# Performance work log

Hardware: AMD Instinct MI355X
Metric: run time of the kernel (lower is better)

Reference implementation:

```python
import jax
import jax.numpy as jnp
from jax import lax
import numpy as np

D_MODEL = 1024
BATCH = 8
SEQ = 4096
DEPTH = 4

D_A = D_MODEL // 2
A_HEAD_DIM = 128
A_HEADS = D_A // A_HEAD_DIM
A_CHUNK = 64
D_B = D_MODEL // 4
B_BLOCKS = 4
B_BLOCK_DIM = D_B // B_BLOCKS
CONV_WIDTH = 4
LRU_C = 8.0
D_C = D_MODEL // 4
C_GROUPS = 4
C_GROUP_DIM = D_C // C_GROUPS
C_CHUNK = 128

D_MIX = D_A + D_B + D_C
SPLIT_SIZES = (D_A, D_A, D_A, D_A, D_B, D_B, D_C, D_C)
D_IN = sum(SPLIT_SIZES)
D_FF = ((8 * D_MODEL // 3 + 127) // 128) * 128
EPS = 1e-6


def rmsnorm(x, gain):
    x32 = x.astype(jnp.float32)
    y = x32 * lax.rsqrt(jnp.mean(x32 * x32, axis=-1, keepdims=True) + EPS)
    return (y * gain.astype(jnp.float32)).astype(x.dtype)


def group_rmsnorm(x, gain, n_groups):
    shp = x.shape
    x32 = x.astype(jnp.float32).reshape(shp[:-1] + (n_groups, shp[-1] // n_groups))
    y = x32 * lax.rsqrt(jnp.mean(x32 * x32, axis=-1, keepdims=True) + EPS)
    return y.reshape(shp) * gain.astype(jnp.float32)


def swiglu(x, w_gate, w_up, w_down):
    return (jax.nn.silu(x @ w_gate) * (x @ w_up)) @ w_down


def hgrn2(q, f_logit, i, g, lower_bound, norm_gain):
    bsz, seq, _ = q.shape
    n_chunks = seq // A_CHUNK
    f32 = jnp.float32
    q = jax.nn.silu(q.astype(f32))
    lb = lower_bound.astype(f32)
    forget = lb + (1.0 - lb) * jax.nn.sigmoid(f_logit.astype(f32))
    k = 1.0 - forget
    log_f = jnp.log(forget)

    def to_chunks(t):
        return t.reshape(bsz, n_chunks, A_CHUNK, A_HEADS, A_HEAD_DIM).transpose(1, 0, 3, 2, 4)

    qc, kc, vc = to_chunks(q), to_chunks(k), to_chunks(i.astype(f32))
    bc = jnp.cumsum(to_chunks(log_f), axis=3)
    causal = jnp.tril(jnp.ones((A_CHUNK, A_CHUNK), bool))[:, :, None]

    def chunk_step(state, inp):
        q_t, k_t, v_t, b_t = inp
        diff = jnp.where(causal, b_t[:, :, :, None, :] - b_t[:, :, None, :, :], -jnp.inf)
        scores = jnp.einsum('bhtk,bhtsk,bhsk->bhts', q_t, jnp.exp(diff), k_t)
        out = (jnp.einsum('bhts,bhsv->bhtv', scores, v_t)
               + jnp.einsum('bhtk,bhkv->bhtv', q_t * jnp.exp(b_t), state))
        b_end = b_t[:, :, -1:, :]
        state = (jnp.exp(b_end[:, :, 0, :, None]) * state
                 + jnp.einsum('bhsk,bhsv->bhkv', k_t * jnp.exp(b_end - b_t), v_t))
        return state, out

    state0 = jnp.zeros((bsz, A_HEADS, A_HEAD_DIM, A_HEAD_DIM), f32)
    _, o = lax.scan(chunk_step, state0, (qc, kc, vc, bc))
    o = o.transpose(1, 0, 3, 2, 4).reshape(bsz, seq, D_A)
    o = group_rmsnorm(o, norm_gain, A_HEADS) * jax.nn.silu(g.astype(f32))
    return o.astype(g.dtype)


def rglru(xb, gate, conv_w, conv_b, w_a, b_a, w_x, b_x, lam, norm_gain):
    bsz, seq, _ = xb.shape
    f32 = jnp.float32
    xp = jnp.pad(xb, ((0, 0), (CONV_WIDTH - 1, 0), (0, 0)))
    xc = conv_b + xp[:, 0:seq] * conv_w[0]
    for tap in range(1, CONV_WIDTH):
        xc = xc + xp[:, tap:tap + seq] * conv_w[tap]
    xh = xc.reshape(bsz, seq, B_BLOCKS, B_BLOCK_DIM)
    r = jax.nn.sigmoid((jnp.einsum('blhi,hij->blhj', xh, w_a) + b_a).astype(f32)).reshape(bsz, seq, D_B)
    gate_in = jax.nn.sigmoid((jnp.einsum('blhi,hij->blhj', xh, w_x) + b_x).astype(f32)).reshape(bsz, seq, D_B)
    log_a = -LRU_C * r * jax.nn.softplus(-lam.astype(f32))
    a = jnp.exp(log_a)
    mult = jnp.sqrt(-jnp.expm1(2.0 * log_a))
    u = mult * gate_in * xc.astype(f32)

    def combine(left, right):
        return right[0] * left[0], right[0] * left[1] + right[1]

    _, h = lax.associative_scan(combine, (a, u), axis=1)
    y = h * jax.nn.gelu(gate.astype(f32))
    return group_rmsnorm(y, norm_gain, B_BLOCKS).astype(xb.dtype)


def chunked_sgu(u_in, v_in, w_s, b_s, norm_gain):
    bsz, seq, _ = u_in.shape
    n_chunks = seq // C_CHUNK
    f32 = jnp.float32
    u = jax.nn.gelu(u_in.astype(f32))
    v = jax.nn.gelu(v_in.astype(f32)).reshape(bsz, n_chunks, C_CHUNK, C_GROUPS, C_GROUP_DIM)
    mu = jnp.mean(v, axis=-1, keepdims=True)
    var = jnp.mean(jnp.square(v - mu), axis=-1, keepdims=True)
    v = (v - mu) * lax.rsqrt(var + EPS)
    w = w_s.astype(f32) * jnp.tril(jnp.ones((C_CHUNK, C_CHUNK), f32))
    z = jnp.einsum('gts,bnsgc->bntgc', w, v) + b_s.astype(f32).T[:, :, None]
    y = u * z.reshape(bsz, seq, D_C)
    return group_rmsnorm(y, norm_gain, C_GROUPS).astype(u_in.dtype)


def setup_inputs(seed: int = 0) -> dict:
    key = jax.random.key(seed)
    ks = jax.random.split(key, 32)
    f32 = jnp.float32

    def nrm(k, shape, scale):
        return jax.random.normal(k, shape, f32) * scale

    def gain(k, shape):
        return 1.0 + 0.05 * jax.random.normal(k, shape, f32)

    a0 = jax.random.uniform(ks[15], (DEPTH, D_B), f32, 0.9, 0.999)
    lam = jnp.log(a0) - jnp.log1p(-a0)
    return {
        'x': jax.random.normal(ks[0], (BATCH, SEQ, D_MODEL), f32),
        'ffn1_norm': gain(ks[1], (DEPTH, D_MODEL)),
        'ffn1_wg': nrm(ks[2], (DEPTH, D_MODEL, D_FF), D_MODEL ** -0.5),
        'ffn1_wu': nrm(ks[3], (DEPTH, D_MODEL, D_FF), D_MODEL ** -0.5),
        'ffn1_wd': nrm(ks[4], (DEPTH, D_FF, D_MODEL), D_FF ** -0.5),
        'mix_norm': gain(ks[5], (DEPTH, D_MODEL)),
        'w_in': nrm(ks[6], (DEPTH, D_MODEL, D_IN), D_MODEL ** -0.5),
        'hgrn_lb_logits': nrm(ks[7], (DEPTH, D_A), 0.5),
        'hgrn_norm': gain(ks[8], (DEPTH, D_A)),
        'conv_w': nrm(ks[9], (DEPTH, CONV_WIDTH, D_B), CONV_WIDTH ** -0.5),
        'conv_b': nrm(ks[10], (DEPTH, D_B), 0.02),
        'lru_wa': nrm(ks[11], (DEPTH, B_BLOCKS, B_BLOCK_DIM, B_BLOCK_DIM), B_BLOCK_DIM ** -0.5),
        'lru_ba': nrm(ks[12], (DEPTH, B_BLOCKS, B_BLOCK_DIM), 0.02),
        'lru_wx': nrm(ks[13], (DEPTH, B_BLOCKS, B_BLOCK_DIM, B_BLOCK_DIM), B_BLOCK_DIM ** -0.5),
        'lru_bx': nrm(ks[14], (DEPTH, B_BLOCKS, B_BLOCK_DIM), 0.02),
        'lru_lambda': lam,
        'lru_norm': gain(ks[16], (DEPTH, D_B)),
        'sgu_w': nrm(ks[17], (DEPTH, C_GROUPS, C_CHUNK, C_CHUNK), C_CHUNK ** -0.5),
        'sgu_b': gain(ks[18], (DEPTH, C_GROUPS, C_CHUNK)),
        'sgu_norm': gain(ks[19], (DEPTH, D_C)),
        'w_out': nrm(ks[20], (DEPTH, D_MIX, D_MODEL), D_MIX ** -0.5),
        'ffn2_norm': gain(ks[21], (DEPTH, D_MODEL)),
        'ffn2_wg': nrm(ks[22], (DEPTH, D_MODEL, D_FF), D_MODEL ** -0.5),
        'ffn2_wu': nrm(ks[23], (DEPTH, D_MODEL, D_FF), D_MODEL ** -0.5),
        'ffn2_wd': nrm(ks[24], (DEPTH, D_FF, D_MODEL), D_FF ** -0.5),
        'final_norm': gain(ks[25], (D_MODEL,)),
    }


def reference(x, ffn1_norm, ffn1_wg, ffn1_wu, ffn1_wd, mix_norm, w_in, hgrn_lb_logits, hgrn_norm,
              conv_w, conv_b, lru_wa, lru_ba, lru_wx, lru_bx, lru_lambda, lru_norm,
              sgu_w, sgu_b, sgu_norm, w_out, ffn2_norm, ffn2_wg, ffn2_wu, ffn2_wd, final_norm):
    lb_soft = jax.nn.softmax(hgrn_lb_logits.astype(jnp.float32), axis=0)
    lower_bounds = jnp.cumsum(lb_soft, axis=0) - lb_soft[0]
    split_points = [int(p) for p in np.cumsum(SPLIT_SIZES)[:-1]]
    h = x
    for layer in range(DEPTH):
        h = h + 0.5 * swiglu(rmsnorm(h, ffn1_norm[layer]), ffn1_wg[layer], ffn1_wu[layer], ffn1_wd[layer])
        z = rmsnorm(h, mix_norm[layer]) @ w_in[layer]
        q, f_logit, i, g, xb, gate, u, v = jnp.split(z, split_points, axis=-1)
        out_a = hgrn2(q, f_logit, i, g, lower_bounds[layer], hgrn_norm[layer])
        out_b = rglru(xb, gate, conv_w[layer], conv_b[layer], lru_wa[layer], lru_ba[layer],
                      lru_wx[layer], lru_bx[layer], lru_lambda[layer], lru_norm[layer])
        out_c = chunked_sgu(u, v, sgu_w[layer], sgu_b[layer], sgu_norm[layer])
        h = h + jnp.concatenate([out_a, out_b, out_c], axis=-1) @ w_out[layer]
        h = h + 0.5 * swiglu(rmsnorm(h, ffn2_norm[layer]), ffn2_wg[layer], ffn2_wu[layer], ffn2_wd[layer])
    return rmsnorm(h, final_norm)
```

## Files before the change

kernel.hip:

```cpp
#include <hip/hip_runtime.h>
#include <hip/hip_cooperative_groups.h>
#include <cstdio>
#include <cstdint>
namespace cg = cooperative_groups;
namespace pg8 {
#define PG8_LAS __attribute__((address_space(3)))
typedef unsigned short bf16_t;
typedef short bf16x8 __attribute__((ext_vector_type(8)));
typedef float f32x4 __attribute__((ext_vector_type(4)));
typedef unsigned u32x4 __attribute__((ext_vector_type(4)));
constexpr int BM = 256, BK = 64, HALF = 128, HTB = HALF * BK * 2  , STAGE_BYTES = 8 * HTB, NXCD = 8, WGM = 8;

__host__ __device__ __forceinline__ int lds_byte(int r, int c) { const int st = (r >> 4) * 2 + (c >> 5), rr = r & 15, cc = c & 31, ob = rr * 64 + cc * 2; return st * 1024 + (ob ^ (((ob >> 9) & 1) << 5)); }
__host__ __device__ __forceinline__ void stage_rc(int b, int& R, int& C) { const int st = b / 1024, sb = b % 1024, swz = sb ^ (((sb >> 9) & 1) << 5); R = (st >> 1) * 16 + swz / 64; C = (st & 1) * 32 + (swz % 64) / 2; }
__host__ __device__ __forceinline__ int perm32(int rho) { const int n = rho >> 4, i = rho & 15; return 8 * (i >> 2) + 4 * n + (i & 3); }

struct Unit { int pm, pn; };
struct Gemm { const bf16_t* A; const bf16_t* Bt; int M, N, K; };

struct StaticOrder {
    int nM, nN, nwg, G, c;
    __host__ __device__ void init(int M, int N, int G_, int c_) { nM = M / BM; nN = N / BM; nwg = nM * nN; G = G_; c = c_; }
    __host__ __device__ bool next(int i, Unit& u) const {
        const long L = (long)i * G + c; if (L >= nwg) return false;
// ... 177 lines not shown
#undef PG8_SCHED
}
}

#define LAS __attribute__((address_space(3)))
typedef unsigned short bf16;
typedef short bf16x8 __attribute__((ext_vector_type(8)));
typedef float f32x4 __attribute__((ext_vector_type(4)));
typedef unsigned u32x4 __attribute__((ext_vector_type(4)));
typedef unsigned u32x2 __attribute__((ext_vector_type(2)));
using pg8::cvt_pk_bf16;
using pg8::fsigmoid;

#ifndef HG_SCALE
#define HG_SCALE 1.0f
#endif
#ifndef LR_SCALE
#define LR_SCALE 1.0f
#endif
#ifndef SG_SCALE
#define SG_SCALE 1.0f
#endif
#ifndef GEMM_MASK
#define GEMM_MASK 0
#endif
constexpr int NWAVES = 8, NTHREADS = 512;
constexpr int DEPTH = 4, BATCH = 8, SEQ = 4096, D = 1024, T = BATCH * SEQ, FF = 2816, DIN = 3072;
constexpr float EPS = 1e-6f;
constexpr int LDS_BYTES = 147456;
constexpr int ZQ = 0, ZF = 512, ZI = 1024, ZG = 1536, ZX = 2048, ZGATE = 2304, ZU = 2560, ZV = 2816;
constexpr size_t MiB = 1u << 20;
constexpr size_t W_GU = (size_t)2 * FF * D * 2, W_D = (size_t)D * FF * 2, W_IN = (size_t)DIN * D * 2, W_OUT = (size_t)D * D * 2;
constexpr size_t OFF_GU1 = 0, OFF_D1 = OFF_GU1 + W_GU, OFF_IN = OFF_D1 + W_D, OFF_OUT = OFF_IN + W_IN, OFF_GU2 = OFF_OUT + W_OUT, OFF_D2 = OFF_GU2 + W_GU, W_LAYER = OFF_D2 + W_D;
constexpr size_t WS_W = 1 * MiB, WS_XN = WS_W + DEPTH * W_LAYER, WS_Z = WS_XN + (size_t)T * D * 2, WS_HS = WS_Z + (size_t)T * DIN * 2, WS_HD = WS_HS + (size_t)256 * 65536, WS_LE = WS_HD + 256 * 512, WS_LH = WS_LE + 256 * 512, WS_LP = WS_LH + (size_t)T * 256 * 4, WS_END = WS_LP + (size_t)T * 256 * 4;

struct Args { const float* in[26]; float* out; unsigned char* ws; };
typedef const Args __attribute__((address_space(4))) CArgs;
enum { I_X = 0, I_F1N, I_F1G, I_F1U, I_F1D, I_MIXN, I_WIN, I_LB, I_HN, I_CW, I_CB, I_WA, I_BA, I_WX, I_BX, I_LAM, I_LN, I_SW, I_SB, I_SN, I_WOUT, I_F2N, I_F2G, I_F2U, I_F2D, I_FN };

__device__ __forceinline__ float bf2f(unsigned short h) { return __uint_as_float((unsigned)h << 16); }
__device__ __forceinline__ unsigned short f2bf(float f) { return (unsigned short)(cvt_pk_bf16(f, 0.f) & 0xffffu); }
__device__ __forceinline__ float gelu_t(float x) { return x * fsigmoid(1.5957691216f * (x + 0.044715f * x * x * x)); }
__device__ __forceinline__ float silu_f(float x) { return x * fsigmoid(x); }
__device__ __forceinline__ float wave_sum(float v) {
#pragma unroll
    for (int o = 1; o < 64; o <<= 1) v += __shfl_xor(v, o);
    return v;
}
#define BLOCK_SYNC() do { asm volatile("s_waitcnt lgkmcnt(0)" ::: "memory"); __builtin_amdgcn_s_barrier(); asm volatile("" ::: "memory"); } while (0)
__device__ __forceinline__ int opaque_tid() { int t = threadIdx.x; asm volatile("" : "+v"(t)); return t; }

__device__ __forceinline__ void transpose_item(const float* W, int K, int N, bf16* WT, int k0, int n0, int drow0, LAS float* scr, int lane) {
#pragma unroll 8
    for (int i = 0; i < 32; ++i) { const int kk = 2 * i + (lane >> 5); scr[kk * 33 + (lane & 31)] = W[(size_t)(k0 + kk) * N + n0 + (lane & 31)]; }
    asm volatile("s_waitcnt lgkmcnt(0)" ::: "memory");
    const int c = lane & 7;
#pragma unroll
    for (int j = 0; j < 4; ++j) { const int n = (lane >> 3) + 8 * j; const LAS float* s = scr + (8 * c) * 33 + n;
        u32x4 o; o.x = cvt_pk_bf16(s[0 * 33], s[1 * 33]); o.y = cvt_pk_bf16(s[2 * 33], s[3 * 33]); o.z = cvt_pk_bf16(s[4 * 33], s[5 * 33]); o.w = cvt_pk_bf16(s[6 * 33], s[7 * 33]);
        *(u32x4*)(WT + (size_t)(drow0 + n) * K + k0 + 8 * c) = o; }
    asm volatile("s_waitcnt lgkmcnt(0)" ::: "memory");
}
__device__ __forceinline__ void convert_weights(CArgs& a, LAS unsigned char* lds, int gw, int NGW, int wave, int lane) {
    LAS float* scr = (LAS float*)(lds + wave * 16384);
    constexpr int I_FFU = (D / 64) * (FF / 32), I_FFD = (FF / 64) * (D / 32), I_IN_ = (D / 64) * (DIN / 32), I_OUT_ = (D / 64) * (D / 32);
    constexpr int PER_LAYER = 4 * I_FFU + 2 * I_FFD + I_IN_ + I_OUT_;
    for (int it = gw; it < DEPTH * PER_LAYER; it += NGW) {
        const int layer = it / PER_LAYER; int r = it % PER_LAYER;
        bf16* wl = (bf16*)(a.ws + WS_W + (size_t)layer * W_LAYER);
        const float* src; int K, N; bf16* dst; int mode = 0;
        if (r < I_FFU) { src = a.in[I_F1G] + (size_t)layer * D * FF; K = D; N = FF; dst = wl + OFF_GU1 / 2; mode = 1; }
        else if ((r -= I_FFU) < I_FFU) { src = a.in[I_F1U] + (size_t)layer * D * FF; K = D; N = FF; dst = wl + OFF_GU1 / 2; mode = 2; }
        else if ((r -= I_FFU) < I_FFD) { src = a.in[I_F1D] + (size_t)layer * D * FF; K = FF; N = D; dst = wl + OFF_D1 / 2; }
        else if ((r -= I_FFD) < I_IN_) { src = a.in[I_WIN] + (size_t)layer * D * DIN; K = D; N = DIN; dst = wl + OFF_IN / 2; }
        else if ((r -= I_IN_) < I_OUT_) { src = a.in[I_WOUT] + (size_t)layer * D * D; K = D; N = D; dst = wl + OFF_OUT / 2; }
        else if ((r -= I_OUT_) < I_FFU) { src = a.in[I_F2G] + (size_t)layer * D * FF; K = D; N = FF; dst = wl + OFF_GU2 / 2; mode = 1; }
        else if ((r -= I_FFU) < I_FFU) { src = a.in[I_F2U] + (size_t)layer * D * FF; K = D; N = FF; dst = wl + OFF_GU2 / 2; mode = 2; }
        else { r -= I_FFU; src = a.in[I_F2D] + (size_t)layer * D * FF; K = FF; N = D; dst = wl + OFF_D2 / 2; }
        const int nblk = N / 32, kb = r / nblk, nb = r % nblk, n0 = 32 * nb;
        const int drow0 = mode == 0 ? n0 : ((n0 >> 7) * 256 + (n0 & 127) + (mode == 2 ? 128 : 0));
        transpose_item(src, K, N, dst, 64 * kb, n0, drow0, scr, lane);
    }
}
template <bool FINAL>
__device__ __forceinline__ void norm_rows(const float* src, const bf16* y, float ys, float* hdst, const float* gain, bf16* xn, float* fout, int gw, int NGW, int lane) {
    f32x4 gv[4];
#pragma unroll
    for (int j = 0; j < 4; ++j) gv[j] = ((const f32x4*)gain)[lane + 64 * j];
    for (int m0 = gw; m0 < T; m0 += 2 * NGW) {
        f32x4 v[2][4]; u32x2 yw[2][4];
#pragma unroll
        for (int r = 0; r < 2; ++r) { const int m = m0 + r * NGW; const f32x4* xr = (const f32x4*)(src + (size_t)m * D) + lane;
#pragma unroll
            for (int j = 0; j < 4; ++j) v[r][j] = xr[64 * j];
            if (y) { const u32x2* yr = (const u32x2*)(y + (size_t)m * D) + lane;
#pragma unroll
                for (int j = 0; j < 4; ++j) yw[r][j] = yr[64 * j]; } }
        float s[2];
#pragma unroll
        for (int r = 0; r < 2; ++r) { s[r] = 0.f;
            if (y) {
#pragma unroll
                for (int j = 0; j < 4; ++j) { const u32x2 w = yw[r][j];
                    v[r][j].x += ys * __uint_as_float(w.x << 16); v[r][j].y += ys * __uint_as_float(w.x & 0xffff0000u); v[r][j].z += ys * __uint_as_float(w.y << 16); v[r][j].w += ys * __uint_as_float(w.y & 0xffff0000u); } }
#pragma unroll
            for (int j = 0; j < 4; ++j) s[r] += (v[r][j].x * v[r][j].x + v[r][j].y * v[r][j].y) + (v[r][j].z * v[r][j].z + v[r][j].w * v[r][j].w); }
#pragma unroll
        for (int o = 1; o < 64; o <<= 1) { s[0] += __shfl_xor(s[0], o); s[1] += __shfl_xor(s[1], o); }
#pragma unroll
        for (int r = 0; r < 2; ++r) { const int m = m0 + r * NGW; const float rstd = rsqrtf(s[r] * (1.f / D) + EPS);
            if (!FINAL && hdst) { f32x4* hr = (f32x4*)(hdst + (size_t)m * D) + lane;
#pragma unroll
                for (int j = 0; j < 4; ++j) hr[64 * j] = v[r][j]; }
            if (FINAL) { f32x4* o = (f32x4*)(fout + (size_t)m * D) + lane;
#pragma unroll
                for (int j = 0; j < 4; ++j) o[64 * j] = v[r][j] * rstd * gv[j];
            } else { u32x2* o = (u32x2*)(xn + (size_t)m * D) + lane;
#pragma unroll
                for (int j = 0; j < 4; ++j) { const f32x4 q = v[r][j] * rstd * gv[j]; u32x2 w; w.x = cvt_pk_bf16(q.x, q.y); w.y = cvt_pk_bf16(q.z, q.w); o[64 * j] = w; } } }
    }
}

template <int KSTEPS>
__device__ __forceinline__ f32x4 mma16(const LAS bf16* A, int lda, const LAS bf16* B, int ldb, f32x4 acc, int fr, int fq) {
    const LAS bf16* ap = A + fr * lda + fq * 8; const LAS bf16* bp = B + fr * ldb + fq * 8;
#pragma unroll
    for (int kk = 0; kk < KSTEPS; ++kk) {
        const bf16x8 av = *(const LAS bf16x8*)(ap + kk * 32); const bf16x8 bv = *(const LAS bf16x8*)(bp + kk * 32);
        acc = __builtin_amdgcn_mfma_f32_16x16x32_bf16(bv, av, acc, 0, 0, 0);
    }
    return acc;
}

constexpr int QLD = 136, SLD = 72;
constexpr int NSEG = 8, SEG_CHUNKS = SEQ / 64 / NSEG;
template <bool FULL>
__device__ __forceinline__ void hgrn_seg(CArgs& a, LAS unsigned char* lds, int layer, int item, const bf16* z, bf16* mix, float* HS, float* HD) {
    const int tid = opaque_tid(), lane = tid & 63, wave = tid >> 6, fr = lane & 15, fq = lane >> 4;
    const int b = item >> 5, hd = (item >> 3) & 3, sgi = item & 7;
    LAS bf16* Q = (LAS bf16*)(lds);
    LAS bf16* Kt = (LAS bf16*)(lds + 17408);
    LAS bf16* KsT = (LAS bf16*)(lds + 34816);
    LAS bf16* VT = (LAS bf16*)(lds + 53248);
    LAS bf16* S = (LAS bf16*)(lds + 71680);
    LAS bf16* StT = (LAS bf16*)(lds + 80896);
    LAS float* dk = (LAS float*)(lds + 115712);
    LAS float* seg = (LAS float*)(lds + 116224);
    LAS float* red = (LAS float*)(lds + 118272);
    const int ch = tid & 127, tq = tid >> 7;
    float lb;
    { const float* lg = a.in[I_LB] + hd * 128 + ch; const float l0 = lg[0], l1 = lg[512], l2 = lg[1024], l3 = lg[1536];
      const float mx = fmaxf(fmaxf(l0, l1), fmaxf(l2, l3)); const float e0 = __expf(l0 - mx), e1 = __expf(l1 - mx), e2 = __expf(l2 - mx), e3 = __expf(l3 - mx);
      const float inv = 1.f / (e0 + e1 + e2 + e3); lb = (layer >= 1 ? e1 : 0.f) + (layer >= 2 ? e2 : 0.f) + (layer >= 3 ? e3 : 0.f); lb *= inv; }
    const float oml = 1.f - lb;
    f32x4 st[8];
#pragma unroll
    for (int i = 0; i < 8; ++i) st[i] = (f32x4){0.f, 0.f, 0.f, 0.f};
    if (FULL) {
        for (int j = 0; j < sgi; ++j) { const float* Sj = HS + (size_t)(item - sgi + j) * 16384 + (16 * wave + fr) * 128 + 4 * fq; const float* Dj = HD + (item - sgi + j) * 128 + 4 * fq;
#pragma unroll
            for (int kb = 0; kb < 8; ++kb) st[kb] = st[kb] * *(const f32x4*)(Dj + 16 * kb) + *(const f32x4*)(Sj + 16 * kb); }
#pragma unroll
        for (int kb = 0; kb < 8; ++kb) { u32x2 w; w.x = cvt_pk_bf16(st[kb][0], st[kb][1]); w.y = cvt_pk_bf16(st[kb][2], st[kb][3]);
            *(LAS u32x2*)(StT + (16 * wave + fr) * QLD + 16 * kb + 4 * fq) = w; }
    }
    const int tb = wave & 3, vh = wave >> 2;
    const float* gn = a.in[I_HN] + layer * 512 + hd * 128;
    float dsum = 1.f;
    f32x4 ggv[4];
    if (FULL) {
#pragma unroll
        for (int i = 0; i < 4; ++i) ggv[i] = *(const f32x4*)(gn + 16 * ((wave >> 2) * 4 + i) + 4 * fq); }
    unsigned short rf[16], rq[16], ri[16];
    const size_t tseg = (size_t)b * SEQ + (size_t)sgi * SEG_CHUNKS * 64;
    { const bf16* zr = z + (tseg + tq * 16) * DIN + hd * 128 + ch;
#pragma unroll
      for (int j = 0; j < 16; ++j) { rf[j] = zr[(size_t)j * DIN + ZF]; ri[j] = zr[(size_t)j * DIN + ZI]; if (FULL) rq[j] = zr[(size_t)j * DIN + ZQ]; } }
    BLOCK_SYNC();
    for (int c = 0; c < SEG_CHUNKS; ++c) {
        const size_t t0 = tseg + c * 64;
        float bl[16], kv[16]; float run = 1.f;
#pragma unroll
        for (int j = 0; j < 16; ++j) { const float x = fminf(fmaxf(bf2f(rf[j]), -30.f), 30.f); const float e = __expf(-x), sg = __builtin_amdgcn_rcpf(1.f + e);
            const float f = lb + oml * sg; run *= f; bl[j] = run; kv[j] = oml * e * sg; }
        seg[tq * 128 + ch] = run;
        BLOCK_SYNC();
        float prefix = 1.f, total = 1.f;
#pragma unroll
        for (int q = 0; q < 4; ++q) { const float sv = seg[q * 128 + ch]; total *= sv; if (q < tq) prefix *= sv; }
        dsum *= total;
        unsigned ksp[8], vip[8];
#pragma unroll
        for (int j = 0; j < 16; j += 2) {
            float ks2[2];
#pragma unroll
            for (int jj = 0; jj < 2; ++jj) { const int t = j + jj; const float e1 = fmaxf(prefix * bl[t], 1e-35f), e2 = __builtin_amdgcn_rcpf(e1);
                if (FULL) { const float qx = bf2f(rq[t]); const float qv = qx * fsigmoid(qx);
                    Q[(tq * 16 + t) * QLD + ch] = f2bf(qv * e1);
                    Kt[(tq * 16 + t) * QLD + ch] = f2bf(kv[t] * e2); }
                ks2[jj] = kv[t] * (total * e2); }
            ksp[j >> 1] = cvt_pk_bf16(ks2[0], ks2[1]); vip[j >> 1] = (unsigned)ri[j] | ((unsigned)ri[j + 1] << 16);
        }
        { LAS u32x4* kp = (LAS u32x4*)(KsT + ch * SLD + tq * 16); kp[0] = (u32x4){ksp[0], ksp[1], ksp[2], ksp[3]}; kp[1] = (u32x4){ksp[4], ksp[5], ksp[6], ksp[7]};
// ... 53 lines not shown
}

__device__ __forceinline__ void lru_pass1(CArgs& a, LAS unsigned char* lds, int layer, int item, const bf16* z, float* LH, float* LP, float* LE) {
    const int tid = opaque_tid(), lane = tid & 63, wave = tid >> 6, fr = lane & 15, fq = lane >> 4;
    const int b = item >> 5, blk = (item >> 3) & 3, sgi = item & 7;
    LAS bf16* WaT = (LAS bf16*)(lds);
    LAS bf16* WxT = (LAS bf16*)(lds + 9216);
    LAS bf16* XC = (LAS bf16*)(lds + 18432);
    LAS float* XCf = (LAS float*)(lds + 27648);
    LAS float* Af = (LAS float*)(lds + 44032);
    LAS float* Uf = (LAS float*)(lds + 60416);
    LAS float* segP = (LAS float*)(lds + 76800);
    LAS float* segH = (LAS float*)(lds + 78848);
    LAS float* carry = (LAS float*)(lds + 80896);
    const int cbase = blk * 64;
    { const float* wa = a.in[I_WA] + ((size_t)layer * 4 + blk) * 4096; const float* wx = a.in[I_WX] + ((size_t)layer * 4 + blk) * 4096;
      for (int e = tid; e < 4096; e += NTHREADS) { const int i = e >> 6, j = e & 63; WaT[j * SLD + i] = f2bf(wa[e]); WxT[j * SLD + i] = f2bf(wx[e]); } }
    if (tid < 64) { carry[tid] = 0.f; carry[64 + tid] = 1.f; }
    const int ct = tid >> 3, c8 = (tid & 7) * 8;
    float cw[4][8], cb[8];
#pragma unroll
    for (int k = 0; k < 8; ++k) { cb[k] = a.in[I_CB][layer * 256 + cbase + c8 + k];
#pragma unroll
        for (int tap = 0; tap < 4; ++tap) cw[tap][k] = a.in[I_CW][(layer * 4 + tap) * 256 + cbase + c8 + k]; }
    const int tb = wave & 3, jh = wave >> 2;
    float gba[2][4], gbx[2][4], gsp[2][4];
#pragma unroll
    for (int i = 0; i < 2; ++i)
#pragma unroll
        for (int j = 0; j < 4; ++j) { const int col = 16 * (jh * 2 + i) + 4 * fq + j;
            gba[i][j] = a.in[I_BA][layer * 256 + cbase + col]; gbx[i][j] = a.in[I_BX][layer * 256 + cbase + col];
            const float lam = a.in[I_LAM][layer * 256 + cbase + col]; gsp[i][j] = log1pf(__expf(-lam)); }
    const int tl0 = sgi * 512;
    u32x4 xv[4];
#pragma unroll
    for (int tap = 0; tap < 4; ++tap) { const int tt = tl0 + ct + tap - 3; xv[tap] = (u32x4){0u, 0u, 0u, 0u};
        if (tt >= 0) xv[tap] = *(const u32x4*)(z + ((size_t)b * SEQ + tt) * DIN + ZX + cbase + c8); }
    BLOCK_SYNC();
    for (int c = 0; c < 8; ++c) {
        const size_t t0 = (size_t)b * SEQ + tl0 + c * 64;
        { float xc[8];
#pragma unroll
          for (int k = 0; k < 8; ++k) xc[k] = cb[k];
#pragma unroll
          for (int tap = 0; tap < 4; ++tap)
#pragma unroll
              for (int k = 0; k < 4; ++k) { xc[2 * k] += cw[tap][2 * k] * __uint_as_float(xv[tap][k] << 16); xc[2 * k + 1] += cw[tap][2 * k + 1] * __uint_as_float(xv[tap][k] & 0xffff0000u); }
          u32x4 w; w.x = cvt_pk_bf16(xc[0], xc[1]); w.y = cvt_pk_bf16(xc[2], xc[3]); w.z = cvt_pk_bf16(xc[4], xc[5]); w.w = cvt_pk_bf16(xc[6], xc[7]);
          *(LAS u32x4*)(XC + ct * SLD + c8) = w;
          *(LAS f32x4*)(XCf + ct * 64 + c8) = (f32x4){xc[0], xc[1], xc[2], xc[3]}; *(LAS f32x4*)(XCf + ct * 64 + c8 + 4) = (f32x4){xc[4], xc[5], xc[6], xc[7]}; }
        if (c + 1 < 8) {
#pragma unroll
            for (int tap = 0; tap < 4; ++tap) xv[tap] = *(const u32x4*)(z + (t0 + 64 + ct + tap - 3) * DIN + ZX + cbase + c8); }
        BLOCK_SYNC();
#pragma unroll
        for (int i = 0; i < 2; ++i) { const int jb = jh * 2 + i; const f32x4 zero = (f32x4){0.f, 0.f, 0.f, 0.f};
            const f32x4 ga = mma16<2>(XC + 16 * tb * SLD, SLD, WaT + 16 * jb * SLD, SLD, zero, fr, fq);
            const f32x4 gx = mma16<2>(XC + 16 * tb * SLD, SLD, WxT + 16 * jb * SLD, SLD, zero, fr, fq);
            const int t = 16 * tb + fr, col0 = 16 * jb + 4 * fq;
            const f32x4 xcv = *(const LAS f32x4*)(XCf + t * 64 + col0);
            f32x4 av, uv;
#pragma unroll
            for (int j = 0; j < 4; ++j) { const float r = fsigmoid(ga[j] + gba[i][j]), gi = fsigmoid(gx[j] + gbx[i][j]);
                const float la = -8.0f * r * gsp[i][j]; av[j] = __expf(la); uv[j] = __builtin_amdgcn_sqrtf(fmaxf(1.f - av[j] * av[j], 0.f)) * gi * xcv[j]; }
            *(LAS f32x4*)(Af + t * 64 + col0) = av; *(LAS f32x4*)(Uf + t * 64 + col0) = uv; }
        BLOCK_SYNC();
        { float av[8], uv[8]; float P = 1.f, H = 0.f;
#pragma unroll
          for (int k = 0; k < 8; ++k) { av[k] = Af[(wave * 8 + k) * 64 + lane]; uv[k] = Uf[(wave * 8 + k) * 64 + lane]; H = av[k] * H + uv[k]; P *= av[k]; }
          segP[wave * 64 + lane] = P; segH[wave * 64 + lane] = H;
          BLOCK_SYNC();
          float h = carry[lane], p = carry[64 + lane];
          for (int q = 0; q < wave; ++q) { const float sp = segP[q * 64 + lane]; h = sp * h + segH[q * 64 + lane]; p *= sp; }
          float* lh = LH + (t0 + wave * 8) * 256 + cbase + lane; float* lp = LP + (t0 + wave * 8) * 256 + cbase + lane;
#pragma unroll
          for (int k = 0; k < 8; ++k) { h = av[k] * h + uv[k]; p *= av[k]; lh[k * 256] = h; lp[k * 256] = p; }
          BLOCK_SYNC();
          if (wave == 7) { carry[lane] = h; carry[64 + lane] = p; } }
    }
    BLOCK_SYNC();
    if (tid < 64) { LE[item * 128 + tid] = carry[64 + tid]; LE[item * 128 + 64 + tid] = carry[tid]; }
    BLOCK_SYNC();
}
__device__ __forceinline__ void lru_pass2(CArgs& a, int layer, int bx, const bf16* z, bf16* mix, const float* LH, const float* LP, const float* LE) {
    const int tid = opaque_tid();
    const int b = bx >> 5, sgi = (bx >> 2) & 7;
    const int tl = tid >> 3, c8 = (tid & 7) * 8;
#pragma unroll 1
    for (int blk = 0; blk < 4; ++blk) {
        float cin[8];
#pragma unroll
        for (int k = 0; k < 8; ++k) cin[k] = 0.f;
        for (int j = 0; j < sgi; ++j) { const float* le = LE + (size_t)((b * 4 + blk) * 8 + j) * 128 + c8;
            const f32x4 p0 = *(const f32x4*)le, p1 = *(const f32x4*)(le + 4), h0 = *(const f32x4*)(le + 64), h1 = *(const f32x4*)(le + 68);
#pragma unroll
            for (int k = 0; k < 4; ++k) { cin[k] = p0[k] * cin[k] + h0[k]; cin[4 + k] = p1[k] * cin[4 + k] + h1[k]; } }
        const float* ng = a.in[I_LN] + layer * 256 + blk * 64 + c8;
        const f32x4 g0 = *(const f32x4*)ng, g1 = *(const f32x4*)(ng + 4);
#pragma unroll
        for (int hh = 0; hh < 2; ++hh) { const size_t t = (size_t)bx * 128 + hh * 64 + tl;
            const float* lh = LH + t * 256 + blk * 64 + c8; const float* lp = LP + t * 256 + blk * 64 + c8;
            const f32x4 h0 = *(const f32x4*)lh, h1 = *(const f32x4*)(lh + 4), p0 = *(const f32x4*)lp, p1 = *(const f32x4*)(lp + 4);
            const u32x4 gv = *(const u32x4*)(z + t * DIN + ZGATE + blk * 64 + c8);
            float y[8]; float ss = 0.f;
#pragma unroll
            for (int k = 0; k < 4; ++k) { const float ge = __uint_as_float(gv[k] << 16), go = __uint_as_float(gv[k] & 0xffff0000u);
                const float he = (k < 2 ? h0[2 * k] : h1[2 * k - 4]) + (k < 2 ? p0[2 * k] : p1[2 * k - 4]) * cin[2 * k];
                const float ho = (k < 2 ? h0[2 * k + 1] : h1[2 * k - 3]) + (k < 2 ? p0[2 * k + 1] : p1[2 * k - 3]) * cin[2 * k + 1];
                y[2 * k] = he * gelu_t(ge); y[2 * k + 1] = ho * gelu_t(go); ss += y[2 * k] * y[2 * k] + y[2 * k + 1] * y[2 * k + 1]; }
            ss += __shfl_xor(ss, 1); ss += __shfl_xor(ss, 2); ss += __shfl_xor(ss, 4);
            const float rs = rsqrtf(ss * (1.f / 64.f) + EPS);
            u32x4 w; w.x = cvt_pk_bf16(y[0] * rs * g0[0], y[1] * rs * g0[1]); w.y = cvt_pk_bf16(y[2] * rs * g0[2], y[3] * rs * g0[3]);
            w.z = cvt_pk_bf16(y[4] * rs * g1[0], y[5] * rs * g1[1]); w.w = cvt_pk_bf16(y[6] * rs * g1[2], y[7] * rs * g1[3]);
            *(u32x4*)(mix + t * D + 512 + blk * 64 + c8) = w; }
    }
}

__device__ __forceinline__ void sgu_items(CArgs& a, LAS unsigned char* lds, int layer, int first, int stride, const bf16* z, bf16* mix) {
    const int tid = opaque_tid(), lane = tid & 63, wave = tid >> 6, fr = lane & 15, fq = lane >> 4;
    LAS bf16* Wm = (LAS bf16*)(lds);
    LAS bf16* VnT = (LAS bf16*)(lds + 34816);
    int cur_grp = -1;
    for (int it = first; it < BATCH * 32 * 4; it += stride) {
        const int grp = it & 3, bn = it >> 2; const size_t t0 = (size_t)bn * 128;
        if (grp != cur_grp) { cur_grp = grp;
            const float* ws = a.in[I_SW] + ((size_t)layer * 4 + grp) * 16384;
            for (int e = tid; e < 4096; e += NTHREADS) { const int t = e >> 5, s0 = (e & 31) * 4; const f32x4 wv = *(const f32x4*)(ws + t * 128 + s0);
                u32x2 w; w.x = cvt_pk_bf16(s0 <= t ? wv[0] : 0.f, s0 + 1 <= t ? wv[1] : 0.f); w.y = cvt_pk_bf16(s0 + 2 <= t ? wv[2] : 0.f, s0 + 3 <= t ? wv[3] : 0.f);
                *(LAS u32x2*)(Wm + t * QLD + s0) = w; } }
        { const int s = tid >> 2, cq = tid & 3; const bf16* vr = z + (t0 + s) * DIN + ZV + grp * 64 + cq * 16;
          const u32x4 r0 = *(const u32x4*)vr, r1 = *(const u32x4*)(vr + 8);
          float v[16]; float sum = 0.f;
#pragma unroll
          for (int k = 0; k < 4; ++k) { v[2 * k] = gelu_t(__uint_as_float(r0[k] << 16)); v[2 * k + 1] = gelu_t(__uint_as_float(r0[k] & 0xffff0000u));
              v[8 + 2 * k] = gelu_t(__uint_as_float(r1[k] << 16)); v[8 + 2 * k + 1] = gelu_t(__uint_as_float(r1[k] & 0xffff0000u)); }
#pragma unroll
          for (int k = 0; k < 16; ++k) sum += v[k];
          sum += __shfl_xor(sum, 1); sum += __shfl_xor(sum, 2);
          const float mu = sum * (1.f / 64.f); float sq = 0.f;
#pragma unroll
          for (int k = 0; k < 16; ++k) { v[k] -= mu; sq += v[k] * v[k]; }
          sq += __shfl_xor(sq, 1); sq += __shfl_xor(sq, 2);
          const float rs = rsqrtf(sq * (1.f / 64.f) + EPS);
#pragma unroll
          for (int k = 0; k < 16; ++k) VnT[(cq * 16 + k) * QLD + s] = f2bf(v[k] * rs); }
        BLOCK_SYNC();
        { const int t = 16 * wave + fr; f32x4 y[4]; float ss = 0.f;
          const float bias = a.in[I_SB][((size_t)layer * 4 + grp) * 128 + t];
          const bf16* ur = z + (t0 + t) * DIN + ZU + grp * 64;
#pragma unroll
          for (int cb = 0; cb < 4; ++cb) { f32x4 acc = (f32x4){0.f, 0.f, 0.f, 0.f};
              acc = mma16<4>(Wm + 16 * wave * QLD, QLD, VnT + 16 * cb * QLD, QLD, acc, fr, fq);
              const u32x2 uw = *(const u32x2*)(ur + 16 * cb + 4 * fq);
              const float u0 = __uint_as_float(uw.x << 16), u1 = __uint_as_float(uw.x & 0xffff0000u), u2 = __uint_as_float(uw.y << 16), u3 = __uint_as_float(uw.y & 0xffff0000u);
              y[cb] = (f32x4){gelu_t(u0) * (acc[0] + bias), gelu_t(u1) * (acc[1] + bias), gelu_t(u2) * (acc[2] + bias), gelu_t(u3) * (acc[3] + bias)};
              ss += (y[cb][0] * y[cb][0] + y[cb][1] * y[cb][1]) + (y[cb][2] * y[cb][2] + y[cb][3] * y[cb][3]); }
          ss += __shfl_xor(ss, 16); ss += __shfl_xor(ss, 32);
          const float rs = SG_SCALE * rsqrtf(ss * (1.f / 64.f) + EPS);
          const float* ng = a.in[I_SN] + layer * 256 + grp * 64; bf16* mr = mix + (t0 + t) * D + 768 + grp * 64;
#pragma unroll
          for (int cb = 0; cb < 4; ++cb) { const f32x4 gg = *(const f32x4*)(ng + 16 * cb + 4 * fq);
              u32x2 w; w.x = cvt_pk_bf16(y[cb][0] * rs * gg[0], y[cb][1] * rs * gg[1]); w.y = cvt_pk_bf16(y[cb][2] * rs * gg[2], y[cb][3] * rs * gg[3]);
              *(u32x2*)(mr + 16 * cb + 4 * fq) = w; } }
        BLOCK_SYNC();
    }
}

#define XB_TMO      128
#define XB_XCNT(j)  (256  + 64 * (j))
#define XB_XSUB(j)  (1280 + 64 * (j))
#define XB_XGEN(j)  (2304 + 64 * (j))
#define XB_TOP      3328
#define XB_TOPGEN   3392
#define XCD_BAR_WORDS 3456
#define XB_SPIN_CAP (1u << 18)

__device__ __forceinline__ unsigned xb_ld(unsigned* p)              { return __hip_atomic_load(p, __ATOMIC_RELAXED, __HIP_MEMORY_SCOPE_AGENT); }
__device__ __forceinline__ unsigned xb_add(unsigned* p, unsigned v) { return __hip_atomic_fetch_add(p, v, __ATOMIC_RELAXED, __HIP_MEMORY_SCOPE_AGENT); }
__device__ __forceinline__ unsigned xb_xcc_id() { return (unsigned)__builtin_amdgcn_s_getreg((3 << 11) | 20) & 0xFu; }
#define XB_SPIN(cond, bar) do { unsigned _sp = 0; while (cond) { __builtin_amdgcn_s_sleep(1); \
    if ((++_sp & 255u) == 0u) { if (xb_ld(&(bar)[XB_TMO])) break; if (_sp > XB_SPIN_CAP) { atomicAdd(&(bar)[XB_TMO], 1u); break; } } } } while (0)

struct XcdBarrier {
    unsigned* bar; unsigned x;
    volatile LAS unsigned* st;
};

__device__ __forceinline__ XcdBarrier xcd_barrier_post(unsigned* bar, volatile LAS unsigned* st) {
    XcdBarrier b; b.bar = bar; b.x = xb_xcc_id(); b.st = st;
    if (threadIdx.x == 0) (void)xb_add(&bar[XB_XCNT(b.x)], 1u);
    return b;
}
__device__ __forceinline__ void xcd_barrier_complete(unsigned* bar, unsigned x, unsigned& nloc, unsigned& nx) {
    const unsigned G = gridDim.x * gridDim.y * gridDim.z;
    unsigned sum, cnt, mine, sp = 0u;
    for (;;) {
        sum = 0u; cnt = 0u; mine = 0u;
#pragma unroll
        for (unsigned j = 0; j < 16; ++j) { const unsigned c = xb_ld(&bar[XB_XCNT(j)]); sum += c; cnt += (c > 0u) ? 1u : 0u; mine = (j == x) ? c : mine; }
        if (sum == G) break;
        __builtin_amdgcn_s_sleep(1);
        if ((++sp & 255u) == 0u) { if (xb_ld(&bar[XB_TMO])) break; if (sp > XB_SPIN_CAP) { atomicAdd(&bar[XB_TMO], 1u); break; } }
    }
    nloc = mine > 0u ? mine : 1u; nx = cnt > 0u ? cnt : 1u;
}

__device__ __forceinline__ void xcd_barrier(const XcdBarrier& b) {
    asm volatile("s_waitcnt vmcnt(0)" ::: "memory");
    __syncthreads();
    if (threadIdx.x == 0) {
        unsigned* bar = b.bar;
        __builtin_amdgcn_s_waitcnt(0);
        unsigned nloc = b.st[0], nx = b.st[1];
        if (nloc == 0u) { xcd_barrier_complete(bar, b.x, nloc, nx); b.st[0] = nloc; b.st[1] = nx; }
        const unsigned old = xb_add(&bar[XB_XSUB(b.x)], 1u);
        const unsigned gen = old / nloc;
        if (old + 1u == (gen + 1u) * nloc) {
            __builtin_amdgcn_fence(__ATOMIC_RELEASE, "agent");
            asm volatile("s_waitcnt vmcnt(0)" ::: "memory");
            const unsigned og = xb_add(&bar[XB_TOP], 1u);
            const unsigned tg = og / nx;
            if (og + 1u == (tg + 1u) * nx) xb_add(&bar[XB_TOPGEN], 1u);
            else XB_SPIN(xb_ld(&bar[XB_TOPGEN]) == tg, bar);
            __builtin_amdgcn_fence(__ATOMIC_ACQUIRE, "agent");
            xb_add(&bar[XB_XGEN(b.x)], 1u);
            asm volatile("s_waitcnt vmcnt(0)" ::: "memory");
        } else {
            XB_SPIN(xb_ld(&bar[XB_XGEN(b.x)]) == gen, bar);
            __builtin_amdgcn_fence(__ATOMIC_ACQUIRE, "agent");
            asm volatile("s_waitcnt vmcnt(0)" ::: "memory");
        }
    }
    __syncthreads();
}

template <class Epi, int ID>
__device__ __forceinline__ void run_gemm(LAS unsigned char* lds, const bf16* A, const bf16* Bt, int N, int K, int G, int bx, const Epi& E) {
#ifndef NO_GEMM
    if (ID & GEMM_MASK) return;
    pg8::Gemm g{A, Bt, T, N, K}; pg8::StaticOrder S; S.init(T, N, G, bx);
    pg8::gemm_phase<Epi, pg8::StaticOrder, true, true>(lds, g, S, E);
#endif
}
__device__ __forceinline__ CArgs* args_ptr() { CArgs* p = (CArgs*)__builtin_amdgcn_kernarg_segment_ptr(); asm volatile("" : "+s"(p)); return p; }
__global__ void __launch_bounds__(NTHREADS, 2) fwd_kernel(Args a_unused) {
    extern __shared__ __attribute__((aligned(16))) unsigned char lds_raw[];
    LAS unsigned char* lds = (LAS unsigned char*)lds_raw;
    cg::grid_group grid = cg::this_grid();
    volatile LAS unsigned* MISC = (volatile LAS unsigned*)(lds + 131072 + 320);
    if (threadIdx.x < 32) MISC[threadIdx.x] = 0u;
    __syncthreads();
    (void)xcd_barrier_post((unsigned*)args_ptr()->ws, MISC + 8);
#define GRID_BAR() do { XcdBarrier b_; b_.bar = (unsigned*)args_ptr()->ws; b_.x = xb_xcc_id(); b_.st = (volatile LAS unsigned*)(lds + 131072 + 320) + 8; xcd_barrier(b_); } while (0)
    const int tid = threadIdx.x, lane = tid & 63, wave = __builtin_amdgcn_readfirstlane(tid >> 6);
    const int G = gridDim.x, bx = blockIdx.x;
    const int gw = bx * NWAVES + wave, NGW = G * NWAVES;
    { CArgs& a = *args_ptr();
      convert_weights(a, lds, gw, NGW, wave, lane);
      norm_rows<false>(a.in[I_X], nullptr, 0.f, nullptr, a.in[I_F1N], (bf16*)(a.ws + WS_XN), nullptr, gw, NGW, lane); }
    grid.sync();
    GRID_BAR();
    constexpr int NPH = 11;
#pragma nounroll
    for (int ph = 0; ph < DEPTH * NPH; ++ph) {
        const int layer = ph / NPH, p = ph - layer * NPH;
        CArgs& a = *args_ptr();
        float* h = a.out; bf16* xn = (bf16*)(a.ws + WS_XN); bf16* mix = xn; bf16* zb = (bf16*)(a.ws + WS_Z); bf16* act = zb;
        const bf16* wl = (const bf16*)(a.ws + WS_W + (size_t)layer * W_LAYER);
        if (p == 0 || p == 8) {
            run_gemm<pg8::EpiSwiGLU, 1>(lds, xn, wl + (p == 0 ? OFF_GU1 : OFF_GU2) / 2, 2 * FF, D, G, bx, pg8::EpiSwiGLU{act, FF});
        } else if (p == 1 || p == 9 || p == 3 || p == 6) {
            const bool dn = (p == 1 || p == 9);
            const bf16* A = dn ? act : xn; const size_t wo = (p == 1) ? OFF_D1 : (p == 9) ? OFF_D2 : (p == 3) ? OFF_IN : OFF_OUT;
            const int N = (p == 3) ? DIN : D, K = dn ? FF : D; bf16* O = dn ? xn : zb;
            run_gemm<pg8::EpiStoreBf16, 4>(lds, A, wl + wo / 2, N, K, G, bx, pg8::EpiStoreBf16{O, N});
        } else if (p == 4) {
            float* HS = (float*)(a.ws + WS_HS); float* HD = (float*)(a.ws + WS_HD);
            for (int it = bx; it < 256; it += G) if ((it & 7) != 7) hgrn_seg<false>(a, lds, layer, it, zb, mix, HS, HD);
            for (int it = bx; it < 256; it += G) lru_pass1(a, lds, layer, it, zb, (float*)(a.ws + WS_LH), (float*)(a.ws + WS_LP), (float*)(a.ws + WS_LE));
            sgu_items(a, lds, layer, bx, G, zb, mix);
        } else if (p == 5) {
            float* HS = (float*)(a.ws + WS_HS); float* HD = (float*)(a.ws + WS_HD);
            for (int it = bx; it < 256; it += G) hgrn_seg<true>(a, lds, layer, it, zb, mix, HS, HD);
            for (int it = bx; it < 256; it += G) lru_pass2(a, layer, it, zb, mix, (const float*)(a.ws + WS_LH), (const float*)(a.ws + WS_LP), (const float*)(a.ws + WS_LE));
        } else {
            const bf16* y = (p == 7) ? zb : xn; const float ys = (p == 7) ? 1.0f : 0.5f; const int lane = opaque_tid() & 63;
            if (p == 10 && layer == DEPTH - 1) norm_rows<true>(h, y, ys, nullptr, a.in[I_FN], nullptr, a.out, gw, NGW, lane);
            else { const float* gain = (p == 2) ? a.in[I_MIXN] + layer * D : (p == 7) ? a.in[I_F2N] + layer * D : a.in[I_F1N] + (layer + 1) * D;
                norm_rows<false>((ph == 2) ? a.in[I_X] : h, y, ys, h, gain, xn, nullptr, gw, NGW, lane); }
        }
        if (ph + 1 < DEPTH * NPH) GRID_BAR();
    }
}

extern "C" void kernel_launch(void* const* d_in, const int* in_sizes, int n_in, void* d_out, int out_size, void* d_ws, size_t ws_size, hipStream_t stream) {
    static int grid = 0;
    if (grid == 0) {
        if (n_in != 26 || in_sizes[0] != T * D || out_size != T * D || ws_size < WS_END) {
            fprintf(stderr, "kernel_launch: unexpected shapes: n_in %d in0 %d out %d ws %zu (need %zu)\n", n_in, n_in > 0 ? in_sizes[0] : -1, out_size, ws_size, (size_t)WS_END); grid = -1; return; }
        int dev = 0, cus = 0, per_cu = 0;
        (void)hipGetDevice(&dev); (void)hipDeviceGetAttribute(&cus, hipDeviceAttributeMultiprocessorCount, dev);
        if (hipFuncSetAttribute((const void*)fwd_kernel, hipFuncAttributeMaxDynamicSharedMemorySize, LDS_BYTES) != hipSuccess) { fprintf(stderr, "kernel_launch: hipFuncSetAttribute failed\n"); grid = -1; return; }
        if (hipOccupancyMaxActiveBlocksPerMultiprocessor(&per_cu, (const void*)fwd_kernel, NTHREADS, LDS_BYTES) != hipSuccess || per_cu < 1) { fprintf(stderr, "kernel_launch: occupancy query gave %d\n", per_cu); per_cu = 1; }
        (void)hipGetLastError();
        grid = cus * per_cu;
        if (grid < 128) { fprintf(stderr, "kernel_launch: grid %d too small\n", grid); grid = -1; return; }
    }
    if (grid < 0) return;
    if (hipMemsetAsync(d_ws, 0, 65536, stream) != hipSuccess) { fprintf(stderr, "kernel_launch: memset failed\n"); return; }
    Args a{};
    for (int i = 0; i < 26; ++i) a.in[i] = (const float*)d_in[i];
    a.out = (float*)d_out; a.ws = (unsigned char*)d_ws;
    void* args[] = {&a};
    hipError_t e = hipLaunchCooperativeKernel((const void*)fwd_kernel, dim3(grid), dim3(NTHREADS), args, LDS_BYTES, stream);
    if (e != hipSuccess) fprintf(stderr, "kernel_launch: cooperative launch failed: %s (grid %d)\n", hipGetErrorString(e), grid);
}
```

Measured before the change: 6.794 ms.

## Store residual stream in bf16 and precompute LRU carry-in in LDS

The residual stream h is now stored as bf16 in the output buffer instead of fp32, which halves the read and write traffic in every norm phase. Because of this, the final norm has to stage the first half of its rows in workspace and copy them to the output after an extra grid barrier. In lru_pass2, the per-block scan over earlier segment carries is done once per workgroup into LDS instead of being repeated per thread inside each block, and the loads are batched ahead of the compute. Keeping the residual in bf16 loses accumulation precision across layers, which risks numerical drift.

```diff
diff --git a/kernel.hip b/kernel.hip
--- a/kernel.hip
+++ b/kernel.hip
@@ -283,17 +283,21 @@
         transpose_item(src, K, N, dst, 64 * kb, n0, drow0, scr, lane);
     }
 }
-template <bool FINAL>
-__device__ __forceinline__ void norm_rows(const float* src, const bf16* y, float ys, float* hdst, const float* gain, bf16* xn, float* fout, int gw, int NGW, int lane) {
+template <bool HB, bool FINAL>
+__device__ __forceinline__ void norm_rows(const void* src, const bf16* y, float ys, bf16* hdst, const float* gain, bf16* xn, float* fout, float* fstage, int gw, int NGW, int lane) {
     f32x4 gv[4];
 #pragma unroll
     for (int j = 0; j < 4; ++j) gv[j] = ((const f32x4*)gain)[lane + 64 * j];
     for (int m0 = gw; m0 < T; m0 += 2 * NGW) {
         f32x4 v[2][4]; u32x2 yw[2][4];
 #pragma unroll
-        for (int r = 0; r < 2; ++r) { const int m = m0 + r * NGW; const f32x4* xr = (const f32x4*)(src + (size_t)m * D) + lane;
-#pragma unroll
-            for (int j = 0; j < 4; ++j) v[r][j] = xr[64 * j];
+        for (int r = 0; r < 2; ++r) { const int m = m0 + r * NGW;
+            if (HB) { const u32x2* hr = (const u32x2*)((const bf16*)src + (size_t)m * D) + lane;
+#pragma unroll
+                for (int j = 0; j < 4; ++j) { const u32x2 w = hr[64 * j]; v[r][j] = (f32x4){__uint_as_float(w.x << 16), __uint_as_float(w.x & 0xffff0000u), __uint_as_float(w.y << 16), __uint_as_float(w.y & 0xffff0000u)}; }
+            } else { const f32x4* xr = (const f32x4*)((const float*)src + (size_t)m * D) + lane;
+#pragma unroll
+                for (int j = 0; j < 4; ++j) v[r][j] = xr[64 * j]; }
             if (y) { const u32x2* yr = (const u32x2*)(y + (size_t)m * D) + lane;
 #pragma unroll
                 for (int j = 0; j < 4; ++j) yw[r][j] = yr[64 * j]; } }
@@ -310,16 +314,24 @@
         for (int o = 1; o < 64; o <<= 1) { s[0] += __shfl_xor(s[0], o); s[1] += __shfl_xor(s[1], o); }
 #pragma unroll
         for (int r = 0; r < 2; ++r) { const int m = m0 + r * NGW; const float rstd = rsqrtf(s[r] * (1.f / D) + EPS);
-            if (!FINAL && hdst) { f32x4* hr = (f32x4*)(hdst + (size_t)m * D) + lane;
-#pragma unroll
-                for (int j = 0; j < 4; ++j) hr[64 * j] = v[r][j]; }
-            if (FINAL) { f32x4* o = (f32x4*)(fout + (size_t)m * D) + lane;
+            if (!FINAL && hdst) { u32x2* hr = (u32x2*)(hdst + (size_t)m * D) + lane;
+#pragma unroll
+                for (int j = 0; j < 4; ++j) { u32x2 w; w.x = cvt_pk_bf16(v[r][j].x, v[r][j].y); w.y = cvt_pk_bf16(v[r][j].z, v[r][j].w); hr[64 * j] = w; } }
+            if (FINAL) { f32x4* o = (f32x4*)((m >= T / 2 ? fout : fstage) + (size_t)m * D) + lane;
 #pragma unroll
                 for (int j = 0; j < 4; ++j) o[64 * j] = v[r][j] * rstd * gv[j];
             } else { u32x2* o = (u32x2*)(xn + (size_t)m * D) + lane;
 #pragma unroll
                 for (int j = 0; j < 4; ++j) { const f32x4 q = v[r][j] * rstd * gv[j]; u32x2 w; w.x = cvt_pk_bf16(q.x, q.y); w.y = cvt_pk_bf16(q.z, q.w); o[64 * j] = w; } } }
     }
+}
+__device__ __forceinline__ void copy_rows(const float* st, float* out, int gw, int NGW, int lane) {
+    for (int m = gw; m < T / 2; m += NGW) { const f32x4* a = (const f32x4*)(st + (size_t)m * D) + lane; f32x4* o = (f32x4*)(out + (size_t)m * D) + lane;
+        f32x4 v[4];
+#pragma unroll
+        for (int j = 0; j < 4; ++j) v[j] = a[64 * j];
+#pragma unroll
+        for (int j = 0; j < 4; ++j) o[64 * j] = v[j]; }
 }
 
 template <int KSTEPS>
@@ -539,31 +551,39 @@
     if (tid < 64) { LE[item * 128 + tid] = carry[64 + tid]; LE[item * 128 + 64 + tid] = carry[tid]; }
     BLOCK_SYNC();
 }
-__device__ __forceinline__ void lru_pass2(CArgs& a, int layer, int bx, const bf16* z, bf16* mix, const float* LH, const float* LP, const float* LE) {
+__device__ __forceinline__ void lru_pass2(CArgs& a, LAS unsigned char* lds, int layer, int bx, const bf16* z, bf16* mix, const float* LH, const float* LP, const float* LE) {
     const int tid = opaque_tid();
     const int b = bx >> 5, sgi = (bx >> 2) & 7;
     const int tl = tid >> 3, c8 = (tid & 7) * 8;
+    LAS float* cinl = (LAS float*)lds;
+    if (tid < 256) { const float* le = LE + (size_t)((b * 4 + (tid >> 6)) * 8) * 128 + (tid & 63);
+        float P[7], H[7];
+#pragma unroll
+        for (int j = 0; j < 7; ++j) { P[j] = 0.f; H[j] = 0.f; if (j < sgi) { P[j] = le[j * 128]; H[j] = le[j * 128 + 64]; } }
+        float c = 0.f;
+#pragma unroll
+        for (int j = 0; j < 7; ++j) if (j < sgi) c = P[j] * c + H[j];
+        cinl[tid] = c; }
+    BLOCK_SYNC();
 #pragma unroll 1
     for (int blk = 0; blk < 4; ++blk) {
-        float cin[8];
-#pragma unroll
-        for (int k = 0; k < 8; ++k) cin[k] = 0.f;
-        for (int j = 0; j < sgi; ++j) { const float* le = LE + (size_t)((b * 4 + blk) * 8 + j) * 128 + c8;
-            const f32x4 p0 = *(const f32x4*)le, p1 = *(const f32x4*)(le + 4), h0 = *(const f32x4*)(le + 64), h1 = *(const f32x4*)(le + 68);
-#pragma unroll
-            for (int k = 0; k < 4; ++k) { cin[k] = p0[k] * cin[k] + h0[k]; cin[4 + k] = p1[k] * cin[4 + k] + h1[k]; } }
+        const f32x4 ci0 = *(const LAS f32x4*)(cinl + blk * 64 + c8), ci1 = *(const LAS f32x4*)(cinl + blk * 64 + c8 + 4);
+        const float cin[8] = {ci0[0], ci0[1], ci0[2], ci0[3], ci1[0], ci1[1], ci1[2], ci1[3]};
         const float* ng = a.in[I_LN] + layer * 256 + blk * 64 + c8;
         const f32x4 g0 = *(const f32x4*)ng, g1 = *(const f32x4*)(ng + 4);
+        f32x4 h0[2], h1[2], p0[2], p1[2]; u32x4 gv[2];
 #pragma unroll
         for (int hh = 0; hh < 2; ++hh) { const size_t t = (size_t)bx * 128 + hh * 64 + tl;
             const float* lh = LH + t * 256 + blk * 64 + c8; const float* lp = LP + t * 256 + blk * 64 + c8;
-            const f32x4 h0 = *(const f32x4*)lh, h1 = *(const f32x4*)(lh + 4), p0 = *(const f32x4*)lp, p1 = *(const f32x4*)(lp + 4);
-            const u32x4 gv = *(const u32x4*)(z + t * DIN + ZGATE + blk * 64 + c8);
+            h0[hh] = *(const f32x4*)lh; h1[hh] = *(const f32x4*)(lh + 4); p0[hh] = *(const f32x4*)lp; p1[hh] = *(const f32x4*)(lp + 4);
+            gv[hh] = *(const u32x4*)(z + t * DIN + ZGATE + blk * 64 + c8); }
+#pragma unroll
+        for (int hh = 0; hh < 2; ++hh) { const size_t t = (size_t)bx * 128 + hh * 64 + tl;
             float y[8]; float ss = 0.f;
 #pragma unroll
-            for (int k = 0; k < 4; ++k) { const float ge = __uint_as_float(gv[k] << 16), go = __uint_as_float(gv[k] & 0xffff0000u);
-                const float he = (k < 2 ? h0[2 * k] : h1[2 * k - 4]) + (k < 2 ? p0[2 * k] : p1[2 * k - 4]) * cin[2 * k];
-                const float ho = (k < 2 ? h0[2 * k + 1] : h1[2 * k - 3]) + (k < 2 ? p0[2 * k + 1] : p1[2 * k - 3]) * cin[2 * k + 1];
+            for (int k = 0; k < 4; ++k) { const float ge = __uint_as_float(gv[hh][k] << 16), go = __uint_as_float(gv[hh][k] & 0xffff0000u);
+                const float he = (k < 2 ? h0[hh][2 * k] : h1[hh][2 * k - 4]) + (k < 2 ? p0[hh][2 * k] : p1[hh][2 * k - 4]) * cin[2 * k];
+                const float ho = (k < 2 ? h0[hh][2 * k + 1] : h1[hh][2 * k - 3]) + (k < 2 ? p0[hh][2 * k + 1] : p1[hh][2 * k - 3]) * cin[2 * k + 1];
                 y[2 * k] = he * gelu_t(ge); y[2 * k + 1] = ho * gelu_t(go); ss += y[2 * k] * y[2 * k] + y[2 * k + 1] * y[2 * k + 1]; }
             ss += __shfl_xor(ss, 1); ss += __shfl_xor(ss, 2); ss += __shfl_xor(ss, 4);
             const float rs = rsqrtf(ss * (1.f / 64.f) + EPS);
@@ -571,6 +591,7 @@
             w.z = cvt_pk_bf16(y[4] * rs * g1[0], y[5] * rs * g1[1]); w.w = cvt_pk_bf16(y[6] * rs * g1[2], y[7] * rs * g1[3]);
             *(u32x4*)(mix + t * D + 512 + blk * 64 + c8) = w; }
     }
+    BLOCK_SYNC();
 }
 
 __device__ __forceinline__ void sgu_items(CArgs& a, LAS unsigned char* lds, int layer, int first, int stride, const bf16* z, bf16* mix) {
@@ -714,7 +735,7 @@
     const int gw = bx * NWAVES + wave, NGW = G * NWAVES;
     { CArgs& a = *args_ptr();
       convert_weights(a, lds, gw, NGW, wave, lane);
-      norm_rows<false>(a.in[I_X], nullptr, 0.f, nullptr, a.in[I_F1N], (bf16*)(a.ws + WS_XN), nullptr, gw, NGW, lane); }
+      norm_rows<false, false>(a.in[I_X], nullptr, 0.f, nullptr, a.in[I_F1N], (bf16*)(a.ws + WS_XN), nullptr, nullptr, gw, NGW, lane); }
     grid.sync();
     GRID_BAR();
     constexpr int NPH = 11;
@@ -722,7 +743,7 @@
     for (int ph = 0; ph < DEPTH * NPH; ++ph) {
         const int layer = ph / NPH, p = ph - layer * NPH;
         CArgs& a = *args_ptr();
-        float* h = a.out; bf16* xn = (bf16*)(a.ws + WS_XN); bf16* mix = xn; bf16* zb = (bf16*)(a.ws + WS_Z); bf16* act = zb;
+        bf16* h = (bf16*)a.out; bf16* xn = (bf16*)(a.ws + WS_XN); bf16* mix = xn; bf16* zb = (bf16*)(a.ws + WS_Z); bf16* act = zb;
         const bf16* wl = (const bf16*)(a.ws + WS_W + (size_t)layer * W_LAYER);
         if (p == 0 || p == 8) {
             run_gemm<pg8::EpiSwiGLU, 1>(lds, xn, wl + (p == 0 ? OFF_GU1 : OFF_GU2) / 2, 2 * FF, D, G, bx, pg8::EpiSwiGLU{act, FF});
@@ -739,15 +760,17 @@
         } else if (p == 5) {
             float* HS = (float*)(a.ws + WS_HS); float* HD = (float*)(a.ws + WS_HD);
             for (int it = bx; it < 256; it += G) hgrn_seg<true>(a, lds, layer, it, zb, mix, HS, HD);
-            for (int it = bx; it < 256; it += G) lru_pass2(a, layer, it, zb, mix, (const float*)(a.ws + WS_LH), (const float*)(a.ws + WS_LP), (const float*)(a.ws + WS_LE));
+            for (int it = bx; it < 256; it += G) lru_pass2(a, lds, layer, it, zb, mix, (const float*)(a.ws + WS_LH), (const float*)(a.ws + WS_LP), (const float*)(a.ws + WS_LE));
         } else {
             const bf16* y = (p == 7) ? zb : xn; const float ys = (p == 7) ? 1.0f : 0.5f; const int lane = opaque_tid() & 63;
-            if (p == 10 && layer == DEPTH - 1) norm_rows<true>(h, y, ys, nullptr, a.in[I_FN], nullptr, a.out, gw, NGW, lane);
+            if (p == 10 && layer == DEPTH - 1) norm_rows<true, true>(h, y, ys, nullptr, a.in[I_FN], nullptr, a.out, (float*)(a.ws + WS_Z), gw, NGW, lane);
             else { const float* gain = (p == 2) ? a.in[I_MIXN] + layer * D : (p == 7) ? a.in[I_F2N] + layer * D : a.in[I_F1N] + (layer + 1) * D;
-                norm_rows<false>((ph == 2) ? a.in[I_X] : h, y, ys, h, gain, xn, nullptr, gw, NGW, lane); }
+                if (ph == 2) norm_rows<false, false>(a.in[I_X], y, ys, h, gain, xn, nullptr, nullptr, gw, NGW, lane);
+                else norm_rows<true, false>(h, y, ys, h, gain, xn, nullptr, nullptr, gw, NGW, lane); }
         }
-        if (ph + 1 < DEPTH * NPH) GRID_BAR();
-    }
+        GRID_BAR();
+    }
+    { CArgs& a = *args_ptr(); copy_rows((const float*)(a.ws + WS_Z), a.out, gw, NGW, opaque_tid() & 63); }
 }
 
 extern "C" void kernel_launch(void* const* d_in, const int* in_sizes, int n_in, void* d_out, int out_size, void* d_ws, size_t ws_size, hipStream_t stream) {
```

Result: faster. 6.536 ms (-3.8%).
